# Optimization experiments

Hardware: AMD Instinct MI355X
Metric: run time of the kernel (lower is better)

## Reference

```python
import math
import jax
import jax.numpy as jnp
from jax import lax
import numpy as np

D_MODEL = 1024
BATCH = 16
SEQ = 2048
DEPTH = 4
DEC_BATCH = 8
DEC_SEQ = 4096

HEAD_DIM = 64
ROPE_THETA = 10000.0
Q_BLOCK = 128
LN_EPS = 1e-5
RMS_EPS = 1e-6
NEG_INF = -1e30

A_HEADS = 4
A_HALF = HEAD_DIM // 2
A_W = A_HEADS * HEAD_DIM

B_HEADS = 6
B_Q_RANK = 256
B_KV_RANK = 128
B_NOPE = 64
B_ROPE = 32
B_V = 64
B_W = B_HEADS * B_V

C_GROUPS = ((128, 1), (512, 4), (2048, 16))
C_HPG = 2
C_HEADS = C_HPG * len(C_GROUPS)
C_W = C_HEADS * HEAD_DIM

COL_A = 3 * A_W
COL_B = B_Q_RANK + B_KV_RANK + B_ROPE
COL_C = 3 * C_W
IN_COLS = COL_A + COL_B + COL_C
MIX_W = A_W + B_W + C_W

N_GROUPS = 4
EXPERTS_PER_GROUP = 8
N_EXPERTS = N_GROUPS * EXPERTS_PER_GROUP
TOP_K_INNER = 2
D_EXPERT = 512
MOE_BLOCK = 128

DN_ALPHA = (2 * DEPTH) ** 0.25
DN_BETA = (8 * DEPTH) ** -0.25


def rope_tables(seq, dim):
    inv_freq = 1.0 / (ROPE_THETA ** (jnp.arange(0, dim, 2, dtype=jnp.float32) / dim))
    ang = jnp.arange(seq, dtype=jnp.float32)[:, None] * inv_freq[None, :]
    return jnp.cos(ang), jnp.sin(ang)


def apply_rope(x, cos, sin):
    shape = (1, x.shape[1]) + (1,) * (x.ndim - 3) + (cos.shape[-1],)
    c = cos.reshape(shape).astype(x.dtype)
    s = sin.reshape(shape).astype(x.dtype)
    x1, x2 = jnp.split(x, 2, axis=-1)
    return jnp.concatenate([x1 * c - x2 * s, x1 * s + x2 * c], axis=-1)


def layer_norm(x, g, b):
    xf = x.astype(jnp.float32)
    mu = jnp.mean(xf, axis=-1, keepdims=True)
    var = jnp.mean(jnp.square(xf - mu), axis=-1, keepdims=True)
    return ((xf - mu) * lax.rsqrt(var + LN_EPS) * g.astype(jnp.float32) + b.astype(jnp.float32)).astype(x.dtype)


def rms_norm(x, g):
    xf = x.astype(jnp.float32)
    ms = jnp.mean(jnp.square(xf), axis=-1, keepdims=True)
    return (xf * lax.rsqrt(ms + RMS_EPS) * g.astype(jnp.float32)).astype(x.dtype)


def to_query_blocks(t):
    b, s = t.shape[:2]
    return jnp.moveaxis(t.reshape((b, s // Q_BLOCK, Q_BLOCK) + t.shape[2:]), 1, 0)


def from_query_blocks(o):
    o = jnp.moveaxis(o, 0, 1)
    return o.reshape((o.shape[0], o.shape[1] * o.shape[2]) + o.shape[3:])


def differential_attention(q, k, v, lam):
    q = q * (A_HALF ** -0.5)

    def block(qb):
        s = jnp.einsum('bqhcd,bkhcd->bchqk', qb, k, preferred_element_type=jnp.float32)
        p = jax.nn.softmax(s, axis=-1)
        w = (p[:, 0] - lam * p[:, 1]).astype(v.dtype)
        return jnp.einsum('bhqk,bkhd->bqhd', w, v)

    return from_query_blocks(lax.map(block, to_query_blocks(q)))


def latent_attention(q_nope, q_rope, k_nope, k_rope, v):
    scale = (B_NOPE + B_ROPE) ** -0.5

    def block(args):
        qn, qr = args
        s = (jnp.einsum('bqhd,bkhd->bhqk', qn, k_nope, preferred_element_type=jnp.float32)
             + jnp.einsum('bqhr,bkr->bhqk', qr, k_rope, preferred_element_type=jnp.float32)) * scale
        p = jax.nn.softmax(s, axis=-1).astype(v.dtype)
        return jnp.einsum('bhqk,bkhd->bqhd', p, v)

    return from_query_blocks(lax.map(block, (to_query_blocks(q_nope), to_query_blocks(q_rope))))


def dilated_window_attention(q, k, v, r, side):
    b, s_len, h, d = q.shape
    L = s_len // r
    nb = -(-L // side)
    lp = nb * side

    def to_sub(t):
        return jnp.swapaxes(t.reshape(b, L, r, h, d), 1, 2).reshape(b * r, L, h, d)

    def from_sub(t):
        rest = t.shape[2:]
        return jnp.swapaxes(t.reshape((b, r, L) + rest), 1, 2).reshape((b, s_len) + rest)

    qs = to_sub(q * (d ** -0.5))
    qs = jnp.pad(qs, ((0, 0), (0, lp - L), (0, 0), (0, 0))).reshape(b * r, nb, side, h, d)
    pad_kv = ((0, 0), (side, lp - L + side), (0, 0), (0, 0))

    def windows(t):
        tb = jnp.pad(to_sub(t), pad_kv).reshape(b * r, nb + 2, side, h, d)
        return jnp.concatenate([tb[:, :-2], tb[:, 1:-1], tb[:, 2:]], axis=2)

    kw, vw = windows(k), windows(v)
    s = jnp.einsum('bnqhd,bnkhd->bnhqk', qs, kw, preferred_element_type=jnp.float32)
    qi = jnp.arange(side)[:, None]
    kt = jnp.arange(3 * side)[None, :]
    rel = kt - side - qi
    kidx = jnp.arange(nb)[:, None, None] * side + kt[None] - side
    valid = (jnp.abs(rel) <= side)[None] & (kidx >= 0) & (kidx < L)
    s = jnp.where(valid[None, :, None], s, NEG_INF)
    lse = jax.nn.logsumexp(s, axis=-1)
    p = jnp.exp(s - lse[..., None]).astype(v.dtype)
    o = jnp.einsum('bnhqk,bnkhd->bnqhd', p, vw).reshape(b * r, lp, h, d)[:, :L]
    lse = jnp.swapaxes(lse, 2, 3).reshape(b * r, lp, h)[:, :L]
    return from_sub(o), from_sub(lse)


def dilated_mixture_attention(q, k, v):
    outs, lses = [], []
    for g, (window, dil) in enumerate(C_GROUPS):
        hs = slice(g * C_HPG, (g + 1) * C_HPG)
        o, l = dilated_window_attention(q[:, :, hs], k[:, :, hs], v[:, :, hs], dil, window // (2 * dil))
        outs.append(o)
        lses.append(l)
    alpha = jax.nn.softmax(jnp.stack(lses), axis=0)
    return jnp.concatenate([o * a[..., None].astype(o.dtype) for o, a in zip(outs, alpha)], axis=2)


def expert_dispatch(xf, eid, ew, w1, w3, w2):
    n, d = xf.shape
    a = n * TOP_K_INNER
    e_flat = eid.reshape(a).astype(jnp.int32)
    order = jnp.argsort(e_flat)
    e_sorted = e_flat[order]
    counts = jnp.bincount(e_flat, length=N_EXPERTS).astype(jnp.int32)
    padded = (counts + MOE_BLOCK - 1) // MOE_BLOCK * MOE_BLOCK
    pad_end = jnp.cumsum(padded)
    pad_start = pad_end - padded
    start = jnp.cumsum(counts) - counts
    dest = pad_start[e_sorted] + jnp.arange(a, dtype=jnp.int32) - start[e_sorted]
    n_blocks = -(-(a + N_EXPERTS * (MOE_BLOCK - 1)) // MOE_BLOCK)
    p_len = n_blocks * MOE_BLOCK
    slot_tok = jnp.full((p_len,), n, jnp.int32).at[dest].set((order // TOP_K_INNER).astype(jnp.int32))
    slot_w = jnp.zeros((p_len,), xf.dtype).at[dest].set(ew.reshape(a)[order].astype(xf.dtype))
    blk_start = jnp.arange(n_blocks, dtype=jnp.int32) * MOE_BLOCK
    blk_exp = jnp.minimum(jnp.searchsorted(pad_end, blk_start, side='right'), N_EXPERTS - 1)
    x_pad = jnp.concatenate([xf, jnp.zeros((1, d), xf.dtype)], axis=0)

    def run(args):
        tok, e = args
        xb = x_pad[tok]
        hid = jax.nn.silu(xb @ w1[e]) * (xb @ w3[e])
        return hid @ w2[e]

    yb = lax.map(run, (slot_tok.reshape(n_blocks, MOE_BLOCK), blk_exp)).reshape(p_len, d)
    y = jnp.zeros((n + 1, d), xf.dtype).at[slot_tok].add(yb * slot_w[:, None])
    return y[:n]


def hierarchical_moe(x, w_coarse, w_fine, w1, w3, w2):
    b, s, d = x.shape
    xf = x.reshape(b * s, d)
    cl = jnp.einsum('nd,dg->ng', xf, w_coarse).astype(jnp.float32)
    cp = jax.nn.softmax(cl, axis=-1)
    grp = jnp.argmax(cl, axis=-1)
    pg = jnp.take_along_axis(cp, grp[:, None], axis=1)[:, 0]
    fl = jnp.einsum('nd,gde->nge', xf, w_fine).astype(jnp.float32)
    fl = jnp.take_along_axis(fl, grp[:, None, None], axis=1)[:, 0]
    tv, ti = lax.top_k(fl, TOP_K_INNER)
    tw = jax.nn.softmax(tv, axis=-1) * pg[:, None]
    eid = grp[:, None] * EXPERTS_PER_GROUP + ti
    return expert_dispatch(xf, eid, tw, w1, w3, w2).reshape(b, s, d)


def encoder_layer(x, layer_idx, rope_a, rope_b, rope_c, w_in, lam_vecs, subln_g, q_norm_g, w_uq,
                  kv_norm_g, w_ukv, w_out, ln1_g, ln1_b, w_coarse, w_fine, w1, w3, w2, ln2_g, ln2_b):
    b, s, _ = x.shape
    h = x @ w_in
    h_a, h_b, h_c = jnp.split(h, [COL_A, COL_A + COL_B], axis=-1)

    qa, ka, va = jnp.split(h_a, 3, axis=-1)
    qa = apply_rope(qa.reshape(b, s, A_HEADS, 2, A_HALF), *rope_a)
    ka = apply_rope(ka.reshape(b, s, A_HEADS, 2, A_HALF), *rope_a)
    va = va.reshape(b, s, A_HEADS, HEAD_DIM)
    lam_init = 0.8 - 0.6 * math.exp(-0.3 * layer_idx)
    lv = lam_vecs.astype(jnp.float32)
    lam = jnp.exp(jnp.sum(lv[0] * lv[1])) - jnp.exp(jnp.sum(lv[2] * lv[3])) + lam_init
    oa = rms_norm(differential_attention(qa, ka, va, lam), subln_g) * (1.0 - lam_init)

    c_q, c_kv, k_rope = jnp.split(h_b, [B_Q_RANK, B_Q_RANK + B_KV_RANK], axis=-1)
    qb = (rms_norm(c_q, q_norm_g) @ w_uq).reshape(b, s, B_HEADS, B_NOPE + B_ROPE)
    q_nope, q_rope = jnp.split(qb, [B_NOPE], axis=-1)
    kvb = (rms_norm(c_kv, kv_norm_g) @ w_ukv).reshape(b, s, B_HEADS, B_NOPE + B_V)
    k_nope, vb = jnp.split(kvb, [B_NOPE], axis=-1)
    ob = latent_attention(q_nope, apply_rope(q_rope, *rope_b), k_nope, apply_rope(k_rope, *rope_b), vb)

    qc, kc, vc = [t.reshape(b, s, C_HEADS, HEAD_DIM) for t in jnp.split(h_c, 3, axis=-1)]
    oc = dilated_mixture_attention(apply_rope(qc, *rope_c), apply_rope(kc, *rope_c), vc)

    mix = jnp.concatenate([oa.reshape(b, s, A_W), ob.reshape(b, s, B_W), oc.reshape(b, s, C_W)], axis=-1) @ w_out
    x = layer_norm(DN_ALPHA * x + mix, ln1_g, ln1_b)
    x = layer_norm(DN_ALPHA * x + hierarchical_moe(x, w_coarse, w_fine, w1, w3, w2), ln2_g, ln2_b)
    return x


def setup_inputs(seed: int = 0) -> dict:
    key = jax.random.key(seed)
    ks = jax.random.split(key, 20)
    f32 = jnp.float32

    def nrm(k, shape, scale):
        return jax.random.normal(k, shape, f32) * scale

    in_scale = np.concatenate([
        np.ones(2 * A_W), np.full(A_W, DN_BETA),
        np.ones(COL_B),
        np.ones(2 * C_W), np.full(C_W, DN_BETA)]).astype(np.float32)
    ukv_scale = np.tile(np.concatenate([np.ones(B_NOPE), np.full(B_V, DN_BETA)]), B_HEADS).astype(np.float32)
    return {
        'x_prompt': nrm(ks[0], (BATCH, SEQ, D_MODEL), 1.0),
        'x_sample': nrm(ks[1], (DEC_BATCH, DEC_SEQ, D_MODEL), 1.0),
        'w_in': nrm(ks[2], (DEPTH, D_MODEL, IN_COLS), D_MODEL ** -0.5) * in_scale,
        'diff_lambda': nrm(ks[3], (DEPTH, 4, A_HALF), 0.1),
        'diff_subln': 1.0 + nrm(ks[4], (DEPTH, HEAD_DIM), 0.1),
        'mla_q_norm': 1.0 + nrm(ks[5], (DEPTH, B_Q_RANK), 0.1),
        'mla_w_uq': nrm(ks[6], (DEPTH, B_Q_RANK, B_HEADS * (B_NOPE + B_ROPE)), B_Q_RANK ** -0.5),
        'mla_kv_norm': 1.0 + nrm(ks[7], (DEPTH, B_KV_RANK), 0.1),
        'mla_w_ukv': nrm(ks[8], (DEPTH, B_KV_RANK, B_HEADS * (B_NOPE + B_V)), B_KV_RANK ** -0.5) * ukv_scale,
        'w_out': nrm(ks[9], (DEPTH, MIX_W, D_MODEL), MIX_W ** -0.5 * DN_BETA),
        'ln1_g': 1.0 + nrm(ks[10], (DEPTH, D_MODEL), 0.1),
        'ln1_b': nrm(ks[11], (DEPTH, D_MODEL), 0.02),
        'moe_w_coarse': nrm(ks[12], (DEPTH, D_MODEL, N_GROUPS), D_MODEL ** -0.5),
        'moe_w_fine': nrm(ks[13], (DEPTH, N_GROUPS, D_MODEL, EXPERTS_PER_GROUP), D_MODEL ** -0.5),
        'moe_w1': nrm(ks[14], (DEPTH, N_EXPERTS, D_MODEL, D_EXPERT), D_MODEL ** -0.5),
        'moe_w3': nrm(ks[15], (DEPTH, N_EXPERTS, D_MODEL, D_EXPERT), D_MODEL ** -0.5 * DN_BETA),
# ... rest of the reference not shown
```

## Files before the change

### kernel.hip

```cpp
#include <hip/hip_runtime.h>
#include <cstdio>
#include <cstdint>

#ifndef OPT_ATTN
#define OPT_ATTN 1
#endif
#ifndef OPT_GEMM
#define OPT_GEMM 1
#endif
#ifndef MK_ONE_LAUNCH
#define MK_ONE_LAUNCH 1
#endif

#define GAS __attribute__((address_space(1)))
#define LAS __attribute__((address_space(3)))
typedef unsigned short bf16_t;
typedef short bf16x8 __attribute__((ext_vector_type(8)));
typedef float f32x4 __attribute__((ext_vector_type(4)));
typedef float f32x2 __attribute__((ext_vector_type(2)));
typedef float f32x16 __attribute__((ext_vector_type(16)));
typedef unsigned u32x4 __attribute__((ext_vector_type(4)));
typedef unsigned u32x2 __attribute__((ext_vector_type(2)));
typedef GAS unsigned gu32;
#define RLX_AGENT __ATOMIC_RELAXED, __HIP_MEMORY_SCOPE_AGENT
// ... 318 lines not shown
__host__ __device__ __forceinline__ void stage_rc(int b, int& R, int& C) { const int st = b / 1024, sb = b % 1024, swz = sb ^ (((sb >> 9) & 1) << 5); R = (st >> 1) * 16 + swz / 64; C = (st & 1) * 32 + (swz % 64) / 2; }
__host__ __device__ __forceinline__ int perm32(int rho) { const int n = rho >> 4, i = rho & 15; return 8 * (i >> 2) + 4 * n + (i & 3); }
struct Unit { int pm, pn, e; const char* a; const char* b; };
__device__ __forceinline__ bool order_next(int i, int G, int c, int nM, int nN, int& pm, int& pn) {
    const int nwg = nM * nN; const long L = (long)i * G + c; if (L >= nwg) return false;
    int wgid = (int)L; { const int q = nwg / NXCD, r = nwg % NXCD, xcd = wgid % NXCD, off = wgid / NXCD; wgid = (xcd < r ? xcd * (q + 1) : r * (q + 1) + (xcd - r) * q) + off; }
    const int nig = WGM * nN, gid = wgid / nig, fm = gid * WGM, gsz = (nM - fm) < WGM ? (nM - fm) : WGM;
    pm = fm + ((wgid % nig) % gsz); pn = (wgid % nig) / gsz; return true;
}
struct DenseSched {
    const char* A; const char* Bt; int nM, nN, G, c; size_t tstepA, tstepB;
    __device__ __forceinline__ void init(const bf16_t* A_, int lda, const bf16_t* Bt_, int M, int N, int K, int G_, int c_) { A = (const char*)A_; Bt = (const char*)Bt_; nM = M / BM; nN = N / BM; G = G_; c = c_; tstepA = (size_t)BM * lda * 2; tstepB = (size_t)BM * K * 2; }
    __device__ __forceinline__ bool next(int i, Unit& u) const { if (!order_next(i, G, c, nM, nN, u.pm, u.pn)) return false; u.e = 0; u.a = A + (size_t)u.pm * tstepA; u.b = Bt + (size_t)u.pn * tstepB; return true; }
    __device__ __forceinline__ unsigned arow(const Unit&, int) const { return 0u; }
};
template <class Epi, bool PAIR> struct EpiApply;
template <class Epi, class Sched, bool GATHER, bool PAIR>
__device__ __forceinline__ void gemm_phase(LAS unsigned char* lds, int tid, int K, int lda, const Sched& S, const Epi& E) {
    const int wid = __builtin_amdgcn_readfirstlane(tid >> 6), lane = tid & 63, wr = wid >> 2, wc = wid & 3, fr = lane & 15, fq = lane >> 4;
    const int nt = K / BK;
    unsigned voffA[2], voffB[2]; int RA[2], CA[2];
#pragma unroll
    for (int i = 0; i < 2; ++i) { int R, C; stage_rc(tid * 16 + i * 8192, R, C); const int Rb = Epi::PERM ? ((R & ~31) + perm32(R & 31)) : R; RA[i] = R; CA[i] = C;
        voffA[i] = (unsigned)(R * lda + C) * 2u; voffB[i] = (unsigned)(Rb * K + C) * 2u; }
    const size_t kstep = (size_t)(BK * 2);
    const size_t hstepA = (size_t)HALF * lda * 2, hstepB = (size_t)HALF * K * 2;
    const unsigned ldsw = (unsigned)wid * 1024u;
    const int aoff = lds_byte(wr * 64 + fr, fq * 8), boff = lds_byte(wc * 32 + fr, fq * 8);
#define PG8_SA(b, h) (((b) * 2 + (h)) * HTB)
#define PG8_SB(b, h) ((4 + (b) * 2 + (h)) * HTB)
// ... 109 lines not shown
                    else { E.put4(u, row, u.pn * BM + bj * HALF + wc * 32 + 4 * fq, acc[ai][bj][m][0]); E.put4(u, row, u.pn * BM + bj * HALF + wc * 32 + 16 + 4 * fq, acc[ai][bj][m][1]); } }
            }
    }
};
template <class Epi> struct EpiApply<Epi, true> {
    static __device__ __forceinline__ void run(const Epi& E, const f32x4 (&acc)[2][2][4][2], const Unit& u, int wr, int wc, int fr, int fq) {
#pragma unroll
        for (int ai = 0; ai < 2; ++ai)
#pragma unroll
            for (int m = 0; m < 4; ++m) { const int row = u.pm * BM + ai * HALF + wr * 64 + m * 16 + fr;
                E.putp8(u, row, u.pn * HALF + wc * 32 + 8 * fq, acc[ai][0][m][0], acc[ai][0][m][1], acc[ai][1][m][0], acc[ai][1][m][1]); }
    }
};
}

__device__ __forceinline__ void rowstat_pass(Frame& F) {
    const bf16_t* H = (const bf16_t*)(F.ws + WS_H); float* rstd = (float*)(F.ws + WS_RSTD);
    for (int m = F.gw; m < NTOK; m += F.NGW) {
        const bf16_t* hr = H + (size_t)m * HP;
        const u32x2 q = *((const u32x2*)(hr + HC_CQ_LAT) + F.lane);
        const unsigned kv = *((const unsigned*)(hr + HC_CKV) + F.lane);
        float a0 = bf2f(q.x & 0xffff), a1 = bf2f(q.x >> 16), a2 = bf2f(q.y & 0xffff), a3 = bf2f(q.y >> 16), b0 = bf2f(kv & 0xffff), b1 = bf2f(kv >> 16);
        const float sq = wave_sum(a0 * a0 + a1 * a1 + a2 * a2 + a3 * a3), sk = wave_sum(b0 * b0 + b1 * b1);
        if (F.lane == 0) { rstd[2 * m] = 1.0f / sqrtf(sq * (1.0f / 256.0f) + RMS_EPS); rstd[2 * m + 1] = 1.0f / sqrtf(sk * (1.0f / 128.0f) + RMS_EPS); }
    }
}
__device__ __forceinline__ void red8(float (&v)[8], int lane) {
    float a[4], b[2], c;
#pragma unroll
    for (int i = 0; i < 4; ++i) a[i] = xpair32(v[i], v[i + 4]);
    { const bool up = (lane & 16) != 0;
#pragma unroll
      for (int i = 0; i < 2; ++i) { const float send = up ? a[i] : a[i + 2], keep = up ? a[i + 2] : a[i]; b[i] = keep + shx<16>(send); } }
    { const bool up = (lane & 8) != 0; const float send = up ? b[0] : b[1], keep = up ? b[1] : b[0]; c = keep + shx<8>(send); }
    c += shx<4>(c); c += shx<2>(c); c += shx<1>(c);
#pragma unroll
    for (int i = 0; i < 8; ++i) v[i] = __uint_as_float(__builtin_amdgcn_readlane(__float_as_uint(c), ((i >> 2) & 1) * 32 + ((i >> 1) & 1) * 16 + (i & 1) * 8));
}
__device__ __forceinline__ void red4(float (&v)[4], int lane) {
    float a[2], c;
#pragma unroll
    for (int i = 0; i < 2; ++i) a[i] = xpair32(v[i], v[i + 2]);
    { const bool up = (lane & 16) != 0; const float send = up ? a[0] : a[1], keep = up ? a[1] : a[0]; c = keep + shx<16>(send); }
    c += shx<8>(c); c += shx<4>(c); c += shx<2>(c); c += shx<1>(c);
#pragma unroll
    for (int i = 0; i < 4; ++i) v[i] = __uint_as_float(__builtin_amdgcn_readlane(__float_as_uint(c), ((i >> 1) & 1) * 32 + (i & 1) * 16));
}
__device__ __forceinline__ void ln1_route_pass(Frame& F, const Args& a, int layer, float* dstf = nullptr) {
    bf16_t* XB = (bf16_t*)(F.ws + WS_XB); float* tw = (float*)(F.ws + WS_TW); int* list = (int*)(F.ws + WS_LIST);
    const float* g = a.ln1_g + layer * DM; const float* bb = a.ln1_b + layer * DM;
    const float* wc = a.moe_w_coarse + (size_t)layer * DM * 4; const float* wf = a.moe_w_fine + (size_t)layer * 4 * DM * 8;
    for (int q = F.tid; q < 4 * 1024 * 2; q += NTHREADS) { const int hf = q & 1, k = (q >> 1) & 1023, gg = q >> 11; const int l = (k & 255) >> 2, e = k & 3, j = k >> 8;
        *(LAS f32x4*)(F.lds + (size_t)(gg * 2048 + ((j * 4 + e) * 2 + hf) * 64 + l) * 16) = *((const f32x4*)wf + q); }
    f32x4 wcr[4][4];
#pragma unroll
    for (int j = 0; j < 4; ++j)
#pragma unroll
        for (int e = 0; e < 4; ++e) wcr[j][e] = *(const f32x4*)(wc + (size_t)(4 * F.lane + 256 * j + e) * 4);
    __syncthreads();
    f32x4 vn[2][4];
#pragma unroll
    for (int rr = 0; rr < 2; ++rr) { const int mm = F.gw + rr * F.NGW; if (mm < NTOK) {
#pragma unroll
        for (int j = 0; j < 4; ++j) vn[rr][j] = *((const f32x4*)(a.out + (size_t)mm * DM) + F.lane + 64 * j); } }
    for (int m0 = F.gw; m0 < NTOK; m0 += 2 * F.NGW) {
        f32x4 vc[2][4];
#pragma unroll
        for (int rr = 0; rr < 2; ++rr)
#pragma unroll
            for (int j = 0; j < 4; ++j) vc[rr][j] = vn[rr][j];
#pragma unroll
        for (int rr = 0; rr < 2; ++rr) { const int mm = m0 + (2 + rr) * F.NGW; if (mm < NTOK) {
#pragma unroll
            for (int j = 0; j < 4; ++j) vn[rr][j] = *((const f32x4*)(a.out + (size_t)mm * DM) + F.lane + 64 * j); } }
#pragma unroll
      for (int rr = 0; rr < 2; ++rr) { const int m = m0 + rr * F.NGW; if (m < NTOK) {
        f32x4 v[4]; float s = 0.f;
#pragma unroll
        for (int j = 0; j < 4; ++j) { v[j] = vc[rr][j]; s += (v[j].x + v[j].y) + (v[j].z + v[j].w); }
        const float mean = wave_sum(s) * (1.f / DM); float s2 = 0.f;
#pragma unroll
        for (int j = 0; j < 4; ++j) { v[j] = v[j] - mean; s2 += (v[j].x * v[j].x + v[j].y * v[j].y) + (v[j].z * v[j].z + v[j].w * v[j].w); }
        const float rs = 1.f / sqrtf(wave_sum(s2) * (1.f / DM) + LN_EPS);
        float cl[4] = {0.f, 0.f, 0.f, 0.f};
#pragma unroll
        for (int j = 0; j < 4; ++j) { const int c = 4 * F.lane + 256 * j; const f32x4 gg = *(const f32x4*)(g + c), bv = *(const f32x4*)(bb + c); v[j] = v[j] * rs * gg + bv;
            u32x2 w; w.x = pk2(v[j].x, v[j].y); w.y = pk2(v[j].z, v[j].w); *((u32x2*)(XB + (size_t)m * DM) + F.lane + 64 * j) = w;
#pragma unroll
            for (int e = 0; e < 4; ++e) { const f32x4 w4 = wcr[j][e]; const float xe = v[j][e]; cl[0] += xe * w4.x; cl[1] += xe * w4.y; cl[2] += xe * w4.z; cl[3] += xe * w4.w; } }
        red4(cl, F.lane);
        int grp = 0; float cm = cl[0];
// ... 7 lines not shown
        const LAS f32x4* wl = (const LAS f32x4*)(F.lds) + grp * 2048 + F.lane;
        float fl[8] = {0.f, 0.f, 0.f, 0.f, 0.f, 0.f, 0.f, 0.f};
#pragma unroll
        for (int j = 0; j < 4; ++j)
#pragma unroll
            for (int e = 0; e < 4; ++e) { const f32x4 wa = wl[((j * 4 + e) * 2) * 64], wb = wl[((j * 4 + e) * 2 + 1) * 64]; const float xe = v[j][e];
                fl[0] += xe * wa.x; fl[1] += xe * wa.y; fl[2] += xe * wa.z; fl[3] += xe * wa.w; fl[4] += xe * wb.x; fl[5] += xe * wb.y; fl[6] += xe * wb.z; fl[7] += xe * wb.w; }
        red8(fl, F.lane);
        int i0 = 0; float v0 = fl[0];
#pragma unroll
        for (int e = 1; e < 8; ++e) if (fl[e] > v0) { v0 = fl[e]; i0 = e; }
        int i1 = -1; float v1 = -3.0e38f;
#pragma unroll
        for (int e = 0; e < 8; ++e) if (e != i0 && fl[e] > v1) { v1 = fl[e]; i1 = e; }
        const float e1 = __expf(v1 - v0), w0 = pg / (1.0f + e1), w1 = pg * e1 / (1.0f + e1);
        if (F.lane < 2 && !dstf) { const int e = grp * 8 + (F.lane == 0 ? i0 : i1); const int a_id = 2 * m + F.lane;
            const unsigned pos = __hip_atomic_fetch_add(F.ctl + CW_CNT + layer * 64 + e, 1u, RLX_AGENT);
            list[(size_t)e * LIST_CAP + pos] = a_id; tw[a_id] = (F.lane == 0) ? w0 : w1; }
          } }
    }
    __syncthreads();
}
__device__ __forceinline__ void ln2_pass(Frame& F, const Args& a, int layer) {
    bf16_t* XB = (bf16_t*)(F.ws + WS_XB); const bf16_t* YB = (const bf16_t*)(F.ws + WS_YB);
    const float* g = a.ln2_g + layer * DM; const float* bb = a.ln2_b + layer * DM; const float* g1 = a.ln1_g + layer * DM; const float* b1 = a.ln1_b + layer * DM;
    f32x4 xn[2][4]; u32x2 pn[2][4], qn[2][4];
#define LN2_LOAD(rr, mm) do { const bf16_t* y0_ = YB + (size_t)(2 * (mm)) * DM; _Pragma("unroll") for (int j = 0; j < 4; ++j) { xn[rr][j] = *((const f32x4*)(a.out + (size_t)(mm) * DM) + F.lane + 64 * j); \
        pn[rr][j] = *((const u32x2*)y0_ + F.lane + 64 * j); qn[rr][j] = *((const u32x2*)(y0_ + DM) + F.lane + 64 * j); } } while (0)
#pragma unroll
    for (int rr = 0; rr < 2; ++rr) { const int mm = F.gw + rr * F.NGW; if (mm < NTOK) LN2_LOAD(rr, mm); }
    for (int m0 = F.gw; m0 < NTOK; m0 += 2 * F.NGW) {
        f32x4 xc[2][4]; u32x2 pc[2][4], qc[2][4];
#pragma unroll
        for (int rr = 0; rr < 2; ++rr)
#pragma unroll
            for (int j = 0; j < 4; ++j) { xc[rr][j] = xn[rr][j]; pc[rr][j] = pn[rr][j]; qc[rr][j] = qn[rr][j]; }
#pragma unroll
        for (int rr = 0; rr < 2; ++rr) { const int mm = m0 + (2 + rr) * F.NGW; if (mm < NTOK) LN2_LOAD(rr, mm); }
#pragma unroll
        for (int rr = 0; rr < 2; ++rr) { const int m = m0 + rr * F.NGW; if (m < NTOK) {
            float* xr = a.out + (size_t)m * DM;
            f32x4 v[4]; float s = 0.f;
            { float s1 = 0.f;
#pragma unroll
              for (int j = 0; j < 4; ++j) { v[j] = xc[rr][j]; s1 += (v[j].x + v[j].y) + (v[j].z + v[j].w); }
              const float mean1 = wave_sum(s1) * (1.f / DM); float q1 = 0.f;
#pragma unroll
              for (int j = 0; j < 4; ++j) { v[j] = v[j] - mean1; q1 += (v[j].x * v[j].x + v[j].y * v[j].y) + (v[j].z * v[j].z + v[j].w * v[j].w); }
              const float rs1 = 1.f / sqrtf(wave_sum(q1) * (1.f / DM) + LN_EPS);
#pragma unroll
              for (int j = 0; j < 4; ++j) { const int c = 4 * F.lane + 256 * j; xc[rr][j] = v[j] * rs1 * *(const f32x4*)(g1 + c) + *(const f32x4*)(b1 + c); } }
#pragma unroll
            for (int j = 0; j < 4; ++j) { v[j] = xc[rr][j] * DN_ALPHA; const u32x2 p = pc[rr][j], q = qc[rr][j];
                v[j].x += bf2f(p.x & 0xffff) + bf2f(q.x & 0xffff); v[j].y += bf2f(p.x >> 16) + bf2f(q.x >> 16); v[j].z += bf2f(p.y & 0xffff) + bf2f(q.y & 0xffff); v[j].w += bf2f(p.y >> 16) + bf2f(q.y >> 16);
                s += (v[j].x + v[j].y) + (v[j].z + v[j].w); }
// ... 9 lines not shown
#undef LN2_LOAD
}
__device__ __forceinline__ void moe_convert(Frame& F, const Args& a, int layer) {
    LAS float* scr = (LAS float*)(F.lds + F.wave * 16384);
    constexpr int I_13 = (1024 / 64) * (1024 / 32), I_2 = (512 / 64) * (1024 / 32), PER_E = I_13 + I_2;
    for (int it = F.gw; it < NEXP * PER_E; it += F.NGW) {
        const int e = it / PER_E; int r = it - e * PER_E; const size_t le = (size_t)layer * NEXP + e;
        if (r < I_13) { const int kb = r / 32, nb = r % 32; const float* src = ((nb >> 2) & 1) ? a.moe_w3 : a.moe_w1;
            const int sc0 = ((32 * nb) >> 8) * 128 + ((32 * nb) & 127);
            transpose_item_v4(src + le * 1024 * 512 + (size_t)(kb * 64) * 512 + sc0, 512, (bf16_t*)(F.ws + WS_W13) + (size_t)e * 1024 * 1024 + (size_t)(nb * 32) * 1024 + kb * 64, 1024, scr, F.lane); }
        else { r -= I_13; const int kb = r / 32, nb = r % 32;
            transpose_item_v4(a.moe_w2 + le * 512 * 1024 + (size_t)(kb * 64) * 1024 + nb * 32, 1024, (bf16_t*)(F.ws + WS_W2) + (size_t)e * 1024 * 512 + (size_t)(nb * 32) * 512 + kb * 64, 512, scr, F.lane); }
    }
}

struct RowSrc { const bf16_t* p; long pitch; };
constexpr int SA_P = 0, SA_V = 4096, SA_AL = 12288, SA_RL = 12544;
template <int NC0, int NC1, int MODE>
__device__ __forceinline__ void sattn_core(const bf16x8* qf, RowSrc k0, RowSrc k1, RowSrc vs, int kb_lo, int kb_hi, int qidx0, float lse_ref, LAS unsigned char* scr, int lane, f32x16* o, float& lse_out) {
    const int r32 = lane & 31, hi = lane >> 5;
    LAS bf16_t* Pb = (LAS bf16_t*)(scr + SA_P); LAS bf16_t* Vb = (LAS bf16_t*)(scr + SA_V); LAS float* Al = (LAS float*)(scr + SA_AL);
    float m = -1.0e30f, l = 0.f;
    if (MODE != 1) { o[0] = f32x16{}; o[1] = f32x16{}; }
    for (int kb = kb_lo; kb < kb_hi; ++kb) {
        const long key = (long)kb * 32 + r32;
        f32x16 s = {};
#pragma unroll
        for (int c = 0; c < NC0; ++c) { const bf16x8 kf = *(const bf16x8*)(k0.p + key * k0.pitch + 16 * c + 8 * hi); s = MFMA32(kf, qf[c], s); }
#pragma unroll
        for (int c = 0; c < NC1; ++c) { const bf16x8 kf = *(const bf16x8*)(k1.p + key * k1.pitch + 16 * c + 8 * hi); s = MFMA32(kf, qf[NC0 + c], s); }
        bool valid[16];
#pragma unroll
        for (int r = 0; r < 16; ++r) { if (MODE == 0) valid[r] = true; else { const int d = kb * 32 + crow(r, hi) - (qidx0 + r32); valid[r] = (d <= 64 && d >= -64); } }
        float p[16];
        if (MODE == 2) {
#pragma unroll
            for (int r = 0; r < 16; ++r) p[r] = valid[r] ? fast_exp2(s[r] - lse_ref) : 0.f;
        } else {
            float mx = -1.0e30f;
#pragma unroll
            for (int r = 0; r < 16; ++r) if (valid[r]) mx = fmaxf(mx, s[r]);
            mx = xmax32(mx);
            const float mn = fmaxf(m, mx), alpha = fast_exp2(m - mn); m = mn;
            float ps = 0.f;
#pragma unroll
            for (int r = 0; r < 16; ++r) { p[r] = valid[r] ? fast_exp2(s[r] - mn) : 0.f; ps += p[r]; }
            l = l * alpha + ps;
            if (MODE == 0) { if (hi == 0) Al[r32] = alpha; }
        }
        if (MODE != 1) {
#pragma unroll
            for (int g = 0; g < 4; ++g) { u32x2 w; w.x = pk2(p[4 * g], p[4 * g + 1]); w.y = pk2(p[4 * g + 2], p[4 * g + 3]); *(LAS u32x2*)(Pb + r32 * 40 + 8 * g + 4 * hi) = w; }
#pragma unroll
            for (int i = 0; i < 4; ++i) { const int idx = i * 64 + lane, kr = idx >> 3, pc = idx & 7; *(LAS u32x4*)(Vb + kr * 72 + pc * 8) = *(const u32x4*)(vs.p + ((long)kb * 32 + kr) * vs.pitch + pc * 8); }
            LDS_WAIT();
            if (MODE == 0) {
#pragma unroll
                for (int r = 0; r < 16; ++r) { const float al = Al[crow(r, hi)]; o[0][r] *= al; o[1][r] *= al; }
            }
#pragma unroll
            for (int st = 0; st < 2; ++st) {
                const bf16x8 pf = *(const LAS bf16x8*)(Pb + r32 * 40 + 16 * st + 8 * hi);
#pragma unroll
                for (int db = 0; db < 2; ++db) { bf16x8 vf;
#pragma unroll
                    for (int j = 0; j < 8; ++j) vf[j] = (short)Vb[(16 * st + 8 * hi + j) * 72 + 32 * db + r32];
                    o[db] = MFMA32(pf, vf, o[db]); }
            }
            LDS_WAIT();
        }
    }
    if (MODE != 2) { l = xsum32(l); lse_out = m + __log2f(l); }
    if (MODE == 0) {
        LAS float* Rl = (LAS float*)(scr + SA_RL);
        if (hi == 0) Rl[r32] = 1.0f / l;
        LDS_WAIT();
#pragma unroll
        for (int r = 0; r < 16; ++r) { const float rl = Rl[crow(r, hi)]; o[0][r] *= rl; o[1][r] *= rl; }
        LDS_WAIT();
    }
}

__device__ __forceinline__ void sattn_phase(Frame& F, const Args& a, int layer, int kind_lo) {
    const bf16_t* H = (const bf16_t*)(F.ws + WS_H); const bf16_t* QB = (const bf16_t*)(F.ws + WS_QB); const bf16_t* KVB = (const bf16_t*)(F.ws + WS_KVB);
    bf16_t* MIX = (bf16_t*)(F.ws + WS_MIX); const float* lsec = (const float*)(F.ws + WS_LSEC);
    LAS unsigned char* scr = F.lds + F.wave * 16384;
// ... 330 lines not shown
__device__ __forceinline__ void moe_up_opt(Frame& F, int layer) {
    LAS int* seg = (LAS int*)(F.lds + RING_BYTES); moe_segments(F, layer, seg);
    const MoeUpSched S{(const char*)(F.ws + WS_XB), (const char*)(F.ws + WS_W13), seg, (const int*)(F.ws + WS_LIST), __builtin_amdgcn_readfirstlane(seg[32]) / 256, F.G, F.bid};
    const EpiHid E{(bf16_t*)(F.ws + WS_HID)};
    pg8::gemm_phase<EpiHid, MoeUpSched, true, true>(F.lds, F.tid, 1024, DM, S, E);
    __syncthreads();
}
__device__ __forceinline__ void moe_down_opt(Frame& F, int layer) {
    LAS int* seg = (LAS int*)(F.lds + RING_BYTES); moe_segments(F, layer, seg);
    const MoeDownSched S{(const char*)(F.ws + WS_HID), (const char*)(F.ws + WS_W2), seg, __builtin_amdgcn_readfirstlane(seg[32]) / 256, F.G, F.bid};
    const EpiYO E{(bf16_t*)(F.ws + WS_YB), (const float*)(F.ws + WS_TW), (const int*)(F.ws + WS_LIST), seg};
    pg8::gemm_phase<EpiYO, MoeDownSched, false, false>(F.lds, F.tid, DEXP, DEXP, S, E);
    __syncthreads();
}
template <class Epi>
__device__ __forceinline__ void og_phase(Frame& F, const bf16_t* A, int lda, const bf16_t* Bt, int M, int N, int K, const Epi& E) {
    pg8::DenseSched S; S.init(A, lda, Bt, M, N, K, F.G, F.bid);
    pg8::gemm_phase<Epi, pg8::DenseSched, false, false>(F.lds, F.tid, K, lda, S, E);
}

constexpr int PH_PER_LAYER = 9, N_PHASES = 1 + DEPTH * PH_PER_LAYER;
__global__ void __launch_bounds__(NTHREADS, 2) fwd(Args args) {
    extern __shared__ __attribute__((aligned(16))) unsigned char lds[];
    Frame F;
    F.lds = (LAS unsigned char*)lds; F.ldsg = lds;
    F.tid = threadIdx.x; F.lane = F.tid & 63; F.wave = __builtin_amdgcn_readfirstlane(F.tid >> 6);
    F.G = gridDim.x; F.bid = blockIdx.x; F.gw = blockIdx.x * NWAVES + F.wave; F.NGW = F.G * NWAVES;
    F.ws = args.ws; F.ctl = (gu32*)(args.ws + WS_CTL);
    volatile LAS unsigned* MISC = (volatile LAS unsigned*)(F.lds + MISC_OFF);
    for (int u = F.tid; u < (LDS_BYTES - RING_BYTES) / 4; u += NTHREADS) ((LAS unsigned*)(F.lds + RING_BYTES))[u] = 0u;
    __syncthreads();
    XcdBarrier bar; bar.bar = (unsigned*)(F.ctl + CW_BAR); bar.x = 0; bar.st = nullptr;
    if (args.use_bar) bar = xcd_barrier_post((unsigned*)(F.ctl + CW_BAR), MISC + 8);
    const int lo = args.ph_lo, hi = args.ph_hi;
#ifndef PH_MASK
#define PH_MASK 0x3ff
#endif
#define IN(k) (lo <= (k) && (k) < hi && (launder(F), true))
#define SEAM(k) do { if (lo <= (k) && (k) + 1 < hi) xcd_barrier(bar); } while (0)
    if ((PH_MASK & 1) && IN(0)) { p0_prologue(F, args);
#ifdef PROBE_DUP_P0
        launder(F); p0_prologue(F, args);
#endif
    }
    SEAM(0);
    for (int layer = 0; layer < DEPTH; ++layer) {
        const int pb = 1 + layer * PH_PER_LAYER;
        if ((PH_MASK & (2 << 0)) && IN(pb + 0)) {   bf16_t* H = (bf16_t*)(F.ws + WS_H);
            const EpiH E{H, (const float2*)(F.ws + WS_ROPE32), (const float2*)(F.ws + WS_ROPE64)};
#if OPT_GEMM
            og_phase(F, (const bf16_t*)(F.ws + WS_XB), DM, (const bf16_t*)(F.ws + WS_WIN) + (size_t)layer * 2560 * 1024, NTOK, 2560, 1024, E);
#ifdef PROBE_DUP_GEMM
            launder(F); og_phase(F, (const bf16_t*)(F.ws + WS_XB), DM, (const bf16_t*)(F.ws + WS_WIN) + (size_t)layer * 2560 * 1024, NTOK, 2560, 1024, E);
#endif
#else
            sg_phase(F, (const bf16_t*)(F.ws + WS_XB), DM, (const bf16_t*)(F.ws + WS_WIN) + (size_t)layer * 2560 * 1024, 1024, NTOK, 2560, 1024, E);
#endif
        }
        SEAM(pb + 0);
        if ((PH_MASK & (2 << 1)) && IN(pb + 1)) { rowstat_pass(F); cstat_phase(F);
#ifdef PROBE_DUP_CSTAT
            launder(F); rowstat_pass(F); cstat_phase(F);
#endif
        }
        SEAM(pb + 1);
        if ((PH_MASK & (2 << 2)) && IN(pb + 2)) {
            bf16_t* H = (bf16_t*)(F.ws + WS_H);
            const EpiUQ Eq{(bf16_t*)(F.ws + WS_QB), (const float*)(F.ws + WS_RSTD), (const float2*)(F.ws + WS_ROPE32)};
#if OPT_GEMM
            og_phase(F, H + HC_CQ_LAT, HP, (const bf16_t*)(F.ws + WS_WUQ) + (size_t)layer * 768 * 256, NTOK, 768, 256, Eq);
            launder(F);
#else
            sg_phase(F, H + HC_CQ_LAT, HP, (const bf16_t*)(F.ws + WS_WUQ) + (size_t)layer * 768 * 256, 256, NTOK, 768, 256, Eq);
#endif
            const EpiUKV Ek{(bf16_t*)(F.ws + WS_KVB), (const float*)(F.ws + WS_RSTD)};
#if OPT_GEMM
            og_phase(F, H + HC_CKV, HP, (const bf16_t*)(F.ws + WS_WUKV) + (size_t)layer * 768 * 256, NTOK, 768, 256, Ek);
// ... 24 lines not shown
        if ((PH_MASK & (2 << 4)) && IN(pb + 4)) {
#ifdef PROBE_DUP_WOUT
            { const EpiRes E0{args.out, layer == 0 ? args.x_prompt : nullptr, args.x_sample, (float*)(F.ws + WS_H)};
              og_phase(F, (const bf16_t*)(F.ws + WS_MIX), DM, (const bf16_t*)(F.ws + WS_WOUT) + (size_t)layer * 1024 * 1024, NTOK, 1024, 1024, E0); launder(F); }
#endif
            const EpiRes E{args.out, layer == 0 ? args.x_prompt : nullptr, args.x_sample, args.out};
#if OPT_GEMM
            og_phase(F, (const bf16_t*)(F.ws + WS_MIX), DM, (const bf16_t*)(F.ws + WS_WOUT) + (size_t)layer * 1024 * 1024, NTOK, 1024, 1024, E);
#else
            sg_phase(F, (const bf16_t*)(F.ws + WS_MIX), DM, (const bf16_t*)(F.ws + WS_WOUT) + (size_t)layer * 1024 * 1024, 1024, NTOK, 1024, 1024, E);
#endif
        }
        SEAM(pb + 4);
        if ((PH_MASK & (2 << 5)) && IN(pb + 5)) {
#ifdef PROBE_DUP_LN1
            ln1_route_pass(F, args, layer, (float*)(F.ws + WS_H)); launder(F);
#endif
            ln1_route_pass(F, args, layer); moe_convert(F, args, layer);
#ifdef PROBE_DUP_CONV
            launder(F); moe_convert(F, args, layer);
#endif
        }
        SEAM(pb + 5);
#if OPT_GEMM
        if ((PH_MASK & (2 << 6)) && IN(pb + 6)) { moe_up_opt(F, layer);
#ifdef PROBE_DUP_MOE
            launder(F); moe_up_opt(F, layer);
#endif
        }
#else
        if ((PH_MASK & (2 << 6)) && IN(pb + 6)) { moe_up_simple(F, layer); }
#endif
        SEAM(pb + 6);
#if OPT_GEMM
        if ((PH_MASK & (2 << 7)) && IN(pb + 7)) { moe_down_opt(F, layer);
#ifdef PROBE_DUP_MOE
            launder(F); moe_down_opt(F, layer);
#endif
        }
#else
        if ((PH_MASK & (2 << 7)) && IN(pb + 7)) { moe_down_simple(F, layer); }
#endif
        SEAM(pb + 7);
        if ((PH_MASK & (2 << 8)) && IN(pb + 8)) { ln2_pass(F, args, layer); }
        SEAM(pb + 8);
    }
#undef IN
#undef SEAM
}

extern "C" void kernel_launch(void* const* d_in, const int* in_sizes, int n_in, void* d_out, int out_size, void* d_ws, size_t ws_size, hipStream_t stream) {
    static int grid = 0;
    if (grid == 0) {
        if (n_in != 19 || out_size != NTOK * DM || ws_size < WS_END) { fprintf(stderr, "kernel_launch: unexpected shapes (n_in %d out %d ws %zu)\n", n_in, out_size, ws_size); grid = -1; return; }
        int dev = 0, cus = 0, per_cu = 0;
        if (hipGetDevice(&dev) != hipSuccess || hipDeviceGetAttribute(&cus, hipDeviceAttributeMultiprocessorCount, dev) != hipSuccess) { grid = -1; return; }
        if (hipFuncSetAttribute((const void*)fwd, hipFuncAttributeMaxDynamicSharedMemorySize, LDS_BYTES) != hipSuccess) { grid = -1; return; }
        if (hipOccupancyMaxActiveBlocksPerMultiprocessor(&per_cu, (const void*)fwd, NTHREADS, LDS_BYTES) != hipSuccess || per_cu < 1) { fprintf(stderr, "kernel_launch: occupancy query says %d\n", per_cu); }
        (void)hipGetLastError();
        grid = cus;
    }
// ... 16 lines not shown
```

Before: 11.95 ms.

## Fuse per-row phases into panel-local GEMM programs and prefetch attention K/V

Adds a panel-owned schedule in which each workgroup processes whole 256-row panels. Within a panel it chains ln2, the input projection, rowstats and the MLA up-projections, and separately the output projection and ln1/routing, using only local syncs. This cuts the number of grid-wide barriers per layer from nine to six. The sliding attention loop now prefetches the next K/V block into registers and uses LDS transpose reads for V instead of scalar gathers. The risks are higher register pressure, load imbalance when panels do not divide evenly across workgroups, and weight reuse reduced to one panel per workgroup.

```diff
diff --git a/kernel.hip b/kernel.hip
--- a/kernel.hip
+++ b/kernel.hip
@@ -356,6 +356,12 @@
     __device__ __forceinline__ bool next(int i, Unit& u) const { if (!order_next(i, G, c, nM, nN, u.pm, u.pn)) return false; u.e = 0; u.a = A + (size_t)u.pm * tstepA; u.b = Bt + (size_t)u.pn * tstepB; return true; }
     __device__ __forceinline__ unsigned arow(const Unit&, int) const { return 0u; }
 };
+struct PanelSched {
+    const char* A; const char* Bt; int pm, nN; size_t tstepB;
+    __device__ __forceinline__ void init(const bf16_t* A_, int lda, const bf16_t* Bt_, int pm_, int N, int K) { pm = pm_; nN = N / BM; A = (const char*)A_ + (size_t)pm_ * BM * lda * 2; Bt = (const char*)Bt_; tstepB = (size_t)BM * K * 2; }
+    __device__ __forceinline__ bool next(int i, Unit& u) const { if (i >= nN) return false; u.pm = pm; int pn = i + (pm % nN); if (pn >= nN) pn -= nN; u.pn = pn; u.e = 0; u.a = A; u.b = Bt + (size_t)pn * tstepB; return true; }
+    __device__ __forceinline__ unsigned arow(const Unit&, int) const { return 0u; }
+};
 template <class Epi, bool PAIR> struct EpiApply;
 template <class Epi, class Sched, bool GATHER, bool PAIR>
 __device__ __forceinline__ void gemm_phase(LAS unsigned char* lds, int tid, int K, int lda, const Sched& S, const Epi& E) {
@@ -495,9 +501,9 @@
 };
 }
 
-__device__ __forceinline__ void rowstat_pass(Frame& F) {
+__device__ __forceinline__ void rowstat_pass(Frame& F, int r_first, int r_stride, int r_end) {
     const bf16_t* H = (const bf16_t*)(F.ws + WS_H); float* rstd = (float*)(F.ws + WS_RSTD);
-    for (int m = F.gw; m < NTOK; m += F.NGW) {
+    for (int m = r_first; m < r_end; m += r_stride) {
         const bf16_t* hr = H + (size_t)m * HP;
         const u32x2 q = *((const u32x2*)(hr + HC_CQ_LAT) + F.lane);
         const unsigned kv = *((const unsigned*)(hr + HC_CKV) + F.lane);
@@ -527,7 +533,7 @@
 #pragma unroll
     for (int i = 0; i < 4; ++i) v[i] = __uint_as_float(__builtin_amdgcn_readlane(__float_as_uint(c), ((i >> 1) & 1) * 32 + (i & 1) * 16));
 }
-__device__ __forceinline__ void ln1_route_pass(Frame& F, const Args& a, int layer, float* dstf = nullptr) {
+__device__ __forceinline__ void ln1_route_pass(Frame& F, const Args& a, int layer, int r_first, int r_stride, int r_end) {
     bf16_t* XB = (bf16_t*)(F.ws + WS_XB); float* tw = (float*)(F.ws + WS_TW); int* list = (int*)(F.ws + WS_LIST);
     const float* g = a.ln1_g + layer * DM; const float* bb = a.ln1_b + layer * DM;
     const float* wc = a.moe_w_coarse + (size_t)layer * DM * 4; const float* wf = a.moe_w_fine + (size_t)layer * 4 * DM * 8;
@@ -541,21 +547,21 @@
     __syncthreads();
     f32x4 vn[2][4];
 #pragma unroll
-    for (int rr = 0; rr < 2; ++rr) { const int mm = F.gw + rr * F.NGW; if (mm < NTOK) {
+    for (int rr = 0; rr < 2; ++rr) { const int mm = r_first + rr * r_stride; if (mm < r_end) {
 #pragma unroll
         for (int j = 0; j < 4; ++j) vn[rr][j] = *((const f32x4*)(a.out + (size_t)mm * DM) + F.lane + 64 * j); } }
-    for (int m0 = F.gw; m0 < NTOK; m0 += 2 * F.NGW) {
+    for (int m0 = r_first; m0 < r_end; m0 += 2 * r_stride) {
         f32x4 vc[2][4];
 #pragma unroll
         for (int rr = 0; rr < 2; ++rr)
 #pragma unroll
             for (int j = 0; j < 4; ++j) vc[rr][j] = vn[rr][j];
 #pragma unroll
-        for (int rr = 0; rr < 2; ++rr) { const int mm = m0 + (2 + rr) * F.NGW; if (mm < NTOK) {
+        for (int rr = 0; rr < 2; ++rr) { const int mm = m0 + (2 + rr) * r_stride; if (mm < r_end) {
 #pragma unroll
             for (int j = 0; j < 4; ++j) vn[rr][j] = *((const f32x4*)(a.out + (size_t)mm * DM) + F.lane + 64 * j); } }
 #pragma unroll
-      for (int rr = 0; rr < 2; ++rr) { const int m = m0 + rr * F.NGW; if (m < NTOK) {
+      for (int rr = 0; rr < 2; ++rr) { const int m = m0 + rr * r_stride; if (m < r_end) {
         f32x4 v[4]; float s = 0.f;
 #pragma unroll
         for (int j = 0; j < 4; ++j) { v[j] = vc[rr][j]; s += (v[j].x + v[j].y) + (v[j].z + v[j].w); }
@@ -593,31 +599,31 @@
 #pragma unroll
         for (int e = 0; e < 8; ++e) if (e != i0 && fl[e] > v1) { v1 = fl[e]; i1 = e; }
         const float e1 = __expf(v1 - v0), w0 = pg / (1.0f + e1), w1 = pg * e1 / (1.0f + e1);
-        if (F.lane < 2 && !dstf) { const int e = grp * 8 + (F.lane == 0 ? i0 : i1); const int a_id = 2 * m + F.lane;
+        if (F.lane < 2) { const int e = grp * 8 + (F.lane == 0 ? i0 : i1); const int a_id = 2 * m + F.lane;
             const unsigned pos = __hip_atomic_fetch_add(F.ctl + CW_CNT + layer * 64 + e, 1u, RLX_AGENT);
             list[(size_t)e * LIST_CAP + pos] = a_id; tw[a_id] = (F.lane == 0) ? w0 : w1; }
           } }
     }
     __syncthreads();
 }
-__device__ __forceinline__ void ln2_pass(Frame& F, const Args& a, int layer) {
+__device__ __forceinline__ void ln2_pass(Frame& F, const Args& a, int layer, int r_first, int r_stride, int r_end) {
     bf16_t* XB = (bf16_t*)(F.ws + WS_XB); const bf16_t* YB = (const bf16_t*)(F.ws + WS_YB);
     const float* g = a.ln2_g + layer * DM; const float* bb = a.ln2_b + layer * DM; const float* g1 = a.ln1_g + layer * DM; const float* b1 = a.ln1_b + layer * DM;
     f32x4 xn[2][4]; u32x2 pn[2][4], qn[2][4];
 #define LN2_LOAD(rr, mm) do { const bf16_t* y0_ = YB + (size_t)(2 * (mm)) * DM; _Pragma("unroll") for (int j = 0; j < 4; ++j) { xn[rr][j] = *((const f32x4*)(a.out + (size_t)(mm) * DM) + F.lane + 64 * j); \
         pn[rr][j] = *((const u32x2*)y0_ + F.lane + 64 * j); qn[rr][j] = *((const u32x2*)(y0_ + DM) + F.lane + 64 * j); } } while (0)
 #pragma unroll
-    for (int rr = 0; rr < 2; ++rr) { const int mm = F.gw + rr * F.NGW; if (mm < NTOK) LN2_LOAD(rr, mm); }
-    for (int m0 = F.gw; m0 < NTOK; m0 += 2 * F.NGW) {
+    for (int rr = 0; rr < 2; ++rr) { const int mm = r_first + rr * r_stride; if (mm < r_end) LN2_LOAD(rr, mm); }
+    for (int m0 = r_first; m0 < r_end; m0 += 2 * r_stride) {
         f32x4 xc[2][4]; u32x2 pc[2][4], qc[2][4];
 #pragma unroll
         for (int rr = 0; rr < 2; ++rr)
 #pragma unroll
             for (int j = 0; j < 4; ++j) { xc[rr][j] = xn[rr][j]; pc[rr][j] = pn[rr][j]; qc[rr][j] = qn[rr][j]; }
 #pragma unroll
-        for (int rr = 0; rr < 2; ++rr) { const int mm = m0 + (2 + rr) * F.NGW; if (mm < NTOK) LN2_LOAD(rr, mm); }
-#pragma unroll
-        for (int rr = 0; rr < 2; ++rr) { const int m = m0 + rr * F.NGW; if (m < NTOK) {
+        for (int rr = 0; rr < 2; ++rr) { const int mm = m0 + (2 + rr) * r_stride; if (mm < r_end) LN2_LOAD(rr, mm); }
+#pragma unroll
+        for (int rr = 0; rr < 2; ++rr) { const int m = m0 + rr * r_stride; if (m < r_end) {
             float* xr = a.out + (size_t)m * DM;
             f32x4 v[4]; float s = 0.f;
             { float s1 = 0.f;
@@ -657,6 +663,9 @@
     }
 }
 
+typedef short at_s16x4 __attribute__((ext_vector_type(4)));
+typedef LAS const unsigned char* at_lds_cptr;
+__device__ __forceinline__ at_s16x4 at_vtr(at_lds_cptr p) { return __builtin_bit_cast(at_s16x4, __builtin_amdgcn_ds_read_tr16_b64_v4i16((LAS at_s16x4*)p)); }
 struct RowSrc { const bf16_t* p; long pitch; };
 constexpr int SA_P = 0, SA_V = 4096, SA_AL = 12288, SA_RL = 12544;
 template <int NC0, int NC1, int MODE>
@@ -665,13 +674,23 @@
     LAS bf16_t* Pb = (LAS bf16_t*)(scr + SA_P); LAS bf16_t* Vb = (LAS bf16_t*)(scr + SA_V); LAS float* Al = (LAS float*)(scr + SA_AL);
     float m = -1.0e30f, l = 0.f;
     if (MODE != 1) { o[0] = f32x16{}; o[1] = f32x16{}; }
+    bf16x8 kn[NC0 + NC1]; u32x4 vn[4];
+#define SA_LOAD(kb_) do { const long key_ = (long)(kb_) * 32 + r32; \
+        _Pragma("unroll") for (int c = 0; c < NC0; ++c) kn[c] = *(const bf16x8*)(k0.p + key_ * k0.pitch + 16 * c + 8 * hi); \
+        _Pragma("unroll") for (int c = 0; c < NC1; ++c) kn[NC0 + c] = *(const bf16x8*)(k1.p + key_ * k1.pitch + 16 * c + 8 * hi); \
+        if (MODE != 1) { _Pragma("unroll") for (int i = 0; i < 4; ++i) { const int idx = i * 64 + lane, kr = idx >> 3, pc = idx & 7; vn[i] = *(const u32x4*)(vs.p + ((long)(kb_) * 32 + kr) * vs.pitch + pc * 8); } } } while (0)
+    if (kb_lo < kb_hi) SA_LOAD(kb_lo);
+    const at_lds_cptr vtb = (at_lds_cptr)(scr + SA_V) + ((8 * hi + ((lane & 15) >> 2)) * 72 + 16 * ((lane >> 4) & 1) + 4 * (lane & 3)) * 2;
     for (int kb = kb_lo; kb < kb_hi; ++kb) {
-        const long key = (long)kb * 32 + r32;
+        bf16x8 kc[NC0 + NC1]; u32x4 vc[4];
+#pragma unroll
+        for (int c = 0; c < NC0 + NC1; ++c) kc[c] = kn[c];
+#pragma unroll
+        for (int i = 0; i < 4; ++i) vc[i] = vn[i];
+        if (kb + 1 < kb_hi) SA_LOAD(kb + 1);
         f32x16 s = {};
 #pragma unroll
-        for (int c = 0; c < NC0; ++c) { const bf16x8 kf = *(const bf16x8*)(k0.p + key * k0.pitch + 16 * c + 8 * hi); s = MFMA32(kf, qf[c], s); }
-#pragma unroll
-        for (int c = 0; c < NC1; ++c) { const bf16x8 kf = *(const bf16x8*)(k1.p + key * k1.pitch + 16 * c + 8 * hi); s = MFMA32(kf, qf[NC0 + c], s); }
+        for (int c = 0; c < NC0 + NC1; ++c) s = MFMA32(kc[c], qf[c], s);
         bool valid[16];
 #pragma unroll
         for (int r = 0; r < 16; ++r) { if (MODE == 0) valid[r] = true; else { const int d = kb * 32 + crow(r, hi) - (qidx0 + r32); valid[r] = (d <= 64 && d >= -64); } }
@@ -695,7 +714,7 @@
 #pragma unroll
             for (int g = 0; g < 4; ++g) { u32x2 w; w.x = pk2(p[4 * g], p[4 * g + 1]); w.y = pk2(p[4 * g + 2], p[4 * g + 3]); *(LAS u32x2*)(Pb + r32 * 40 + 8 * g + 4 * hi) = w; }
 #pragma unroll
-            for (int i = 0; i < 4; ++i) { const int idx = i * 64 + lane, kr = idx >> 3, pc = idx & 7; *(LAS u32x4*)(Vb + kr * 72 + pc * 8) = *(const u32x4*)(vs.p + ((long)kb * 32 + kr) * vs.pitch + pc * 8); }
+            for (int i = 0; i < 4; ++i) { const int idx = i * 64 + lane, kr = idx >> 3, pc = idx & 7; *(LAS u32x4*)(Vb + kr * 72 + pc * 8) = vc[i]; }
             LDS_WAIT();
             if (MODE == 0) {
 #pragma unroll
@@ -705,14 +724,15 @@
             for (int st = 0; st < 2; ++st) {
                 const bf16x8 pf = *(const LAS bf16x8*)(Pb + r32 * 40 + 16 * st + 8 * hi);
 #pragma unroll
-                for (int db = 0; db < 2; ++db) { bf16x8 vf;
-#pragma unroll
-                    for (int j = 0; j < 8; ++j) vf[j] = (short)Vb[(16 * st + 8 * hi + j) * 72 + 32 * db + r32];
+                for (int db = 0; db < 2; ++db) {
+                    const at_s16x4 lo_ = at_vtr(vtb + (16 * st * 72 + 32 * db) * 2), hi_ = at_vtr(vtb + ((16 * st + 4) * 72 + 32 * db) * 2);
+                    const bf16x8 vf = {lo_[0], lo_[1], lo_[2], lo_[3], hi_[0], hi_[1], hi_[2], hi_[3]};
                     o[db] = MFMA32(pf, vf, o[db]); }
             }
             LDS_WAIT();
         }
     }
+#undef SA_LOAD
     if (MODE != 2) { l = xsum32(l); lse_out = m + __log2f(l); }
     if (MODE == 0) {
         LAS float* Rl = (LAS float*)(scr + SA_RL);
@@ -1073,12 +1093,30 @@
     __syncthreads();
 }
 template <class Epi>
+__device__ __forceinline__ void pg_phase(Frame& F, const bf16_t* A, int lda, const bf16_t* Bt, int panel, int N, int K, const Epi& E) {
+    pg8::PanelSched S; S.init(A, lda, Bt, panel, N, K);
+    pg8::gemm_phase<Epi, pg8::PanelSched, false, false>(F.lds, F.tid, K, lda, S, E);
+}
+__device__ __forceinline__ void local_sync(Frame& F) {
+    asm volatile("s_waitcnt vmcnt(0) lgkmcnt(0)" ::: "memory");
+    __syncthreads();
+    if (F.tid == 0) { __builtin_amdgcn_fence(__ATOMIC_ACQUIRE, "agent"); asm volatile("s_waitcnt vmcnt(0)" ::: "memory"); }
+    __syncthreads();
+}
+template <class Epi>
 __device__ __forceinline__ void og_phase(Frame& F, const bf16_t* A, int lda, const bf16_t* Bt, int M, int N, int K, const Epi& E) {
     pg8::DenseSched S; S.init(A, lda, Bt, M, N, K, F.G, F.bid);
     pg8::gemm_phase<Epi, pg8::DenseSched, false, false>(F.lds, F.tid, K, lda, S, E);
 }
 
+#ifndef PANEL_PROG
+#define PANEL_PROG 1
+#endif
+#if PANEL_PROG
+constexpr int PH_PER_LAYER = 6, N_PHASES = 2 + DEPTH * PH_PER_LAYER;
+#else
 constexpr int PH_PER_LAYER = 9, N_PHASES = 1 + DEPTH * PH_PER_LAYER;
+#endif
 __global__ void __launch_bounds__(NTHREADS, 2) fwd(Args args) {
     extern __shared__ __attribute__((aligned(16))) unsigned char lds[];
     Frame F;
@@ -1103,6 +1141,50 @@
 #endif
     }
     SEAM(0);
+#if PANEL_PROG
+    for (int layer = 0; layer < DEPTH; ++layer) {
+        const int pb = 1 + layer * PH_PER_LAYER;
+        if (IN(pb + 0)) {
+            for (int panel = F.bid; panel < NTOK / 256; panel += F.G) {
+                const int r0 = panel * 256;
+                if (layer > 0) { ln2_pass(F, args, layer - 1, r0 + F.wave, NWAVES, r0 + 256); local_sync(F); launder(F); }
+                { bf16_t* H = (bf16_t*)(F.ws + WS_H); const EpiH E{H, (const float2*)(F.ws + WS_ROPE32), (const float2*)(F.ws + WS_ROPE64)};
+                  pg_phase(F, (const bf16_t*)(F.ws + WS_XB), DM, (const bf16_t*)(F.ws + WS_WIN) + (size_t)layer * 2560 * 1024, panel, 2560, 1024, E); }
+                local_sync(F); launder(F);
+                rowstat_pass(F, r0 + F.wave, NWAVES, r0 + 256);
+                local_sync(F); launder(F);
+                { bf16_t* H = (bf16_t*)(F.ws + WS_H); const EpiUQ Eq{(bf16_t*)(F.ws + WS_QB), (const float*)(F.ws + WS_RSTD), (const float2*)(F.ws + WS_ROPE32)};
+                  pg_phase(F, H + HC_CQ_LAT, HP, (const bf16_t*)(F.ws + WS_WUQ) + (size_t)layer * 768 * 256, panel, 768, 256, Eq); }
+                launder(F);
+                { bf16_t* H = (bf16_t*)(F.ws + WS_H); const EpiUKV Ek{(bf16_t*)(F.ws + WS_KVB), (const float*)(F.ws + WS_RSTD)};
+                  pg_phase(F, H + HC_CKV, HP, (const bf16_t*)(F.ws + WS_WUKV) + (size_t)layer * 768 * 256, panel, 768, 256, Ek); }
+                launder(F);
+            }
+        }
+        SEAM(pb + 0);
+        if (IN(pb + 1)) { cstat_phase(F); }
+        SEAM(pb + 1);
+        if (IN(pb + 2)) { attn_ab_phase(F, args, layer); launder(F); sattn_phase(F, args, layer, 10); }
+        SEAM(pb + 2);
+        if (IN(pb + 3)) {
+            for (int panel = F.bid; panel < NTOK / 256; panel += F.G) {
+                const int r0 = panel * 256;
+                { const EpiRes E{args.out, layer == 0 ? args.x_prompt : nullptr, args.x_sample, args.out};
+                  pg_phase(F, (const bf16_t*)(F.ws + WS_MIX), DM, (const bf16_t*)(F.ws + WS_WOUT) + (size_t)layer * 1024 * 1024, panel, 1024, 1024, E); }
+                local_sync(F); launder(F);
+                ln1_route_pass(F, args, layer, r0 + F.wave, NWAVES, r0 + 256);
+                launder(F);
+            }
+            moe_convert(F, args, layer);
+        }
+        SEAM(pb + 3);
+        if (IN(pb + 4)) { moe_up_opt(F, layer); }
+        SEAM(pb + 4);
+        if (IN(pb + 5)) { moe_down_opt(F, layer); }
+        SEAM(pb + 5);
+    }
+    if (IN(1 + DEPTH * PH_PER_LAYER)) { ln2_pass(F, args, DEPTH - 1, F.gw, F.NGW, NTOK); }
+#else
     for (int layer = 0; layer < DEPTH; ++layer) {
         const int pb = 1 + layer * PH_PER_LAYER;
         if ((PH_MASK & (2 << 0)) && IN(pb + 0)) {   bf16_t* H = (bf16_t*)(F.ws + WS_H);
@@ -1117,9 +1199,9 @@
 #endif
         }
         SEAM(pb + 0);
-        if ((PH_MASK & (2 << 1)) && IN(pb + 1)) { rowstat_pass(F); cstat_phase(F);
+        if ((PH_MASK & (2 << 1)) && IN(pb + 1)) { rowstat_pass(F, F.gw, F.NGW, NTOK); cstat_phase(F);
 #ifdef PROBE_DUP_CSTAT
-            launder(F); rowstat_pass(F); cstat_phase(F);
+            launder(F); rowstat_pass(F, F.gw, F.NGW, NTOK); cstat_phase(F);
 #endif
         }
         SEAM(pb + 1);
@@ -1174,9 +1256,8 @@
         SEAM(pb + 4);
         if ((PH_MASK & (2 << 5)) && IN(pb + 5)) {
 #ifdef PROBE_DUP_LN1
-            ln1_route_pass(F, args, layer, (float*)(F.ws + WS_H)); launder(F);
-#endif
-            ln1_route_pass(F, args, layer); moe_convert(F, args, layer);
+#endif
+            ln1_route_pass(F, args, layer, F.gw, F.NGW, NTOK); moe_convert(F, args, layer);
 #ifdef PROBE_DUP_CONV
             launder(F); moe_convert(F, args, layer);
 #endif
@@ -1202,9 +1283,10 @@
         if ((PH_MASK & (2 << 7)) && IN(pb + 7)) { moe_down_simple(F, layer); }
 #endif
         SEAM(pb + 7);
-        if ((PH_MASK & (2 << 8)) && IN(pb + 8)) { ln2_pass(F, args, layer); }
+        if ((PH_MASK & (2 << 8)) && IN(pb + 8)) { ln2_pass(F, args, layer, F.gw, F.NGW, NTOK); }
         SEAM(pb + 8);
     }
+#endif
 #undef IN
 #undef SEAM
 }
```

After: 11.78 ms. No clear change (-1.4%).
